# Kernel optimization log

Hardware: AMD Instinct MI355X
Metric: run time of the kernel (lower is better)

The kernel has to match this reference:

```python
import math
import jax, jax.numpy as jnp
from jax import lax

D_MODEL = 1024
BATCH = 2
SEQ = 16384
DEPTH = 4
DEC_BATCH = 32
DEC_SEQ = 32
PAST_LEN = 1024

CHUNK = 64
N_META = 16
N_A_LAYERS = DEPTH // 2
N_B_LAYERS = DEPTH - N_A_LAYERS
SSM_GROUP = 16
N_GROUPS = D_MODEL // SSM_GROUP
SSM_STATE = 64
HEAD_DIM = 64
N_HEADS = D_MODEL // HEAD_DIM
N_KV_HEADS = 4
Q_PER_KV = N_HEADS // N_KV_HEADS
WINDOW = 128
LEFT_CHUNKS = WINDOW // CHUNK
BAND = WINDOW + CHUNK
N_BUCKETS = 32
MAX_DISTANCE = 128
D_FF = ((8 * D_MODEL // 3 + 255) // 256) * 256
EPS = 1e-6
NEG = -1e30


F32 = jnp.float32


def rmsnorm(x, g):
    xf = x.astype(F32)
    y = xf * lax.rsqrt(jnp.mean(xf * xf, axis=-1, keepdims=True) + EPS)
    return (y * g.astype(F32)).astype(x.dtype)


def swiglu(x, w_in, w_out):
    gate, up = jnp.split(x @ w_in, 2, axis=-1)
    return (jax.nn.silu(gate) * up) @ w_out


def s5_discretize(a_re, a_im, log_dt, b_re, b_im):
    a_re = a_re.astype(F32)
    a_im = a_im.astype(F32)
    dt = jnp.exp(log_dt.astype(F32))[:, None]
    mag = jnp.exp(a_re * dt)
    ang = a_im * dt
    abar_re = mag * jnp.cos(ang)
    abar_im = mag * jnp.sin(ang)
    num_re = abar_re - 1.0
    num_im = abar_im
    inv = 1.0 / (a_re * a_re + a_im * a_im)
    f_re = (num_re * a_re + num_im * a_im) * inv
    f_im = (num_im * a_re - num_re * a_im) * inv
    b_re = b_re.astype(F32)
    b_im = b_im.astype(F32)
    bbar_re = f_re[..., None] * b_re - f_im[..., None] * b_im
    bbar_im = f_re[..., None] * b_im + f_im[..., None] * b_re
    return abar_re, abar_im, bbar_re, bbar_im


def _linrec_combine(e1, e2):
    a1r, a1i, b1r, b1i = e1
    a2r, a2i, b2r, b2i = e2
    return (a2r * a1r - a2i * a1i, a2r * a1i + a2i * a1r,
            a2r * b1r - a2i * b1i + b2r, a2r * b1i + a2i * b1r + b2i)


def s5_block(u, h_re, h_im, disc, c_re, c_im, d_skip):
    abar_re, abar_im, bbar_re, bbar_im = disc
    bu_re = jnp.einsum('blgc,gpc->blgp', u, bbar_re)
    bu_im = jnp.einsum('blgc,gpc->blgp', u, bbar_im)
    first_re = abar_re * h_re - abar_im * h_im + bu_re[:, 0]
    first_im = abar_re * h_im + abar_im * h_re + bu_im[:, 0]
    bu_re = bu_re.at[:, 0].set(first_re)
    bu_im = bu_im.at[:, 0].set(first_im)
    a_re = jnp.broadcast_to(abar_re, bu_re.shape)
    a_im = jnp.broadcast_to(abar_im, bu_im.shape)
    _, _, hs_re, hs_im = lax.associative_scan(_linrec_combine, (a_re, a_im, bu_re, bu_im), axis=1)
    y = (jnp.einsum('blgp,gcp->blgc', hs_re, c_re)
         - jnp.einsum('blgp,gcp->blgc', hs_im, c_im) + d_skip * u)
    return y, hs_re[:, -1], hs_im[:, -1]


def s5_scan(u, h_re, h_im, disc, c_re, c_im, d_skip, block):
    bsz, length = u.shape[:2]
    nb = length // block
    ub = jnp.swapaxes(u.reshape(bsz, nb, block, N_GROUPS, SSM_GROUP), 0, 1)

    def step(carry, u_blk):
        y, hr, hi = s5_block(u_blk, carry[0], carry[1], disc, c_re, c_im, d_skip)
        return (hr, hi), y

    (h_re, h_im), ys = lax.scan(step, (h_re, h_im), ub)
    return jnp.swapaxes(ys, 0, 1).reshape(bsz, length, D_MODEL), h_re, h_im


def a_layer(x, h_re, h_im, l, block, ssm, norm_mix, norm_ffn, w_ffn_in, w_ffn_out):
    a_re, a_im, log_dt, b_re, b_im, c_re, c_im, d_skip, w_glu = ssm
    disc = s5_discretize(a_re[l], a_im[l], log_dt[l], b_re[l], b_im[l])
    bsz, length, _ = x.shape
    u = rmsnorm(x, norm_mix[l]).astype(F32).reshape(bsz, length, N_GROUPS, SSM_GROUP)
    y, h_re, h_im = s5_scan(u, h_re.astype(F32), h_im.astype(F32), disc,
                            c_re[l].astype(F32), c_im[l].astype(F32), d_skip[l].astype(F32), block)
    val, gate = jnp.split(jax.nn.gelu(y).astype(x.dtype) @ w_glu[l], 2, axis=-1)
    x = x + val * jax.nn.sigmoid(gate)
    x = x + swiglu(rmsnorm(x, norm_ffn[l]), w_ffn_in[l], w_ffn_out[l])
    return x, h_re, h_im


def shared_kv(x, norm_kv, w_kv, k_norm):
    k, v = jnp.split(rmsnorm(x, norm_kv) @ w_kv, 2, axis=-1)
    k = k.reshape(*x.shape[:-1], N_KV_HEADS, HEAD_DIM)
    v = v.reshape(*x.shape[:-1], N_KV_HEADS, HEAD_DIM)
    return rmsnorm(k, k_norm), v


def rel_bucket(rel):
    half = N_BUCKETS // 2
    max_exact = half // 2
    n = jnp.abs(rel)
    nf = jnp.maximum(n, 1).astype(F32)
    large = max_exact + (jnp.log(nf / max_exact) / math.log(MAX_DISTANCE / max_exact)
                         * (half - max_exact)).astype(jnp.int32)
    large = jnp.minimum(large, half - 1)
    return jnp.where(rel > 0, half, 0) + jnp.where(n < max_exact, n, large)


def rel_bias_lookup(rel, rel_bias):
    b = rel_bias.astype(F32)[rel_bucket(rel)]
    b = b.reshape(*rel.shape, N_KV_HEADS, Q_PER_KV)
    return jnp.moveaxis(b, 1, -1)


def queries(xn, w_q_l, q_norm_l):
    q = (xn @ w_q_l).reshape(*xn.shape[:-1], N_KV_HEADS, Q_PER_KV, HEAD_DIM)
    return rmsnorm(q, q_norm_l).astype(F32) * (HEAD_DIM ** -0.5)


def sink_attention(q, k_meta, v_meta, k, v, bias_meta, bias_band, band_mask, sinks):
    lm = jnp.einsum('...qkgd,mkd->...qkgm', q, k_meta.astype(F32)) + bias_meta
    lb = jnp.einsum('...qkgd,...skd->...qkgs', q, k.astype(F32)) + bias_band
    lb = jnp.where(band_mask, lb, NEG)
    s = sinks.astype(F32).reshape(N_KV_HEADS, Q_PER_KV, 1)
    m = jnp.maximum(jnp.maximum(lm.max(-1, keepdims=True), lb.max(-1, keepdims=True)), s)
    pm = jnp.exp(lm - m)
    pb = jnp.exp(lb - m)
    den = pm.sum(-1, keepdims=True) + pb.sum(-1, keepdims=True) + jnp.exp(s - m)
    out = (jnp.einsum('...qkgm,mkd->...qkgd', pm, v_meta.astype(F32))
           + jnp.einsum('...qkgs,...skd->...qkgd', pb, v.astype(F32)))
    return out / den


def window_attention_prompt(xn, w_q_l, q_norm_l, sinks_l, w_o_l, k_fr, v_fr, k_meta, v_meta, rel_bias):
    bsz, seq, _ = xn.shape
    nc = seq // CHUNK
    q = queries(xn, w_q_l, q_norm_l).reshape(bsz, nc, CHUNK, N_KV_HEADS, Q_PER_KV, HEAD_DIM)
    pad = ((0, 0), (WINDOW, 0), (0, 0), (0, 0))
    kp = jnp.pad(k_fr, pad).reshape(bsz, nc + LEFT_CHUNKS, CHUNK, N_KV_HEADS, HEAD_DIM)
    vp = jnp.pad(v_fr, pad).reshape(bsz, nc + LEFT_CHUNKS, CHUNK, N_KV_HEADS, HEAD_DIM)
    k_band = jnp.concatenate([kp[:, i:i + nc] for i in range(LEFT_CHUNKS + 1)], axis=2)
    v_band = jnp.concatenate([vp[:, i:i + nc] for i in range(LEFT_CHUNKS + 1)], axis=2)
    qi = jnp.arange(CHUNK)
    sj = jnp.arange(BAND)
    bias_band = rel_bias_lookup(sj[None, :] - WINDOW - qi[:, None], rel_bias)
    t = jnp.arange(seq)
    mj = jnp.arange(N_META)
    bias_meta = rel_bias_lookup(mj[None, :] - N_META - t[:, None], rel_bias).reshape(
        nc, CHUNK, N_KV_HEADS, Q_PER_KV, N_META)
    key_chunk = jnp.arange(nc)[:, None] - LEFT_CHUNKS + sj[None, :] // CHUNK
    mask = (key_chunk >= 0)[:, None, None, None, :]
    out = sink_attention(q, k_meta, v_meta, k_band, v_band, bias_meta, bias_band, mask, sinks_l)
    return out.reshape(bsz, seq, N_HEADS * HEAD_DIM).astype(xn.dtype) @ w_o_l


def window_attention_sample(xn, w_q_l, q_norm_l, sinks_l, w_o_l, cache_k, cache_v, k_new, v_new,
                            k_meta, v_meta, rel_bias):
    bsz, ds, _ = xn.shape
    q = queries(xn, w_q_l, q_norm_l)
    k = jnp.concatenate([cache_k.astype(k_new.dtype), k_new], axis=1)
    v = jnp.concatenate([cache_v.astype(v_new.dtype), v_new], axis=1)
    qi = jnp.arange(ds)
    sj = jnp.arange(WINDOW + ds)
    bias_band = rel_bias_lookup(sj[None, :] - WINDOW - qi[:, None], rel_bias)
    t = PAST_LEN + qi
    mj = jnp.arange(N_META)
    bias_meta = rel_bias_lookup(mj[None, :] - N_META - t[:, None], rel_bias)
    out = sink_attention(q, k_meta, v_meta, k, v, bias_meta, bias_band, jnp.asarray(True), sinks_l)
    return out.reshape(bsz, ds, N_HEADS * HEAD_DIM).astype(xn.dtype) @ w_o_l


def setup_inputs(seed: int = 0) -> dict:
    key = jax.random.key(seed)
    k = jax.random.split(key, 28)

    def nrm(kk, shape, scale):
        return jax.random.normal(kk, shape, F32) * scale

    def gain(kk, shape):
        return 1.0 + 0.02 * jax.random.normal(kk, shape, F32)

    na, nb, g, p, c = N_A_LAYERS, N_B_LAYERS, N_GROUPS, SSM_STATE, SSM_GROUP
    hd_all = N_HEADS * HEAD_DIM
    kv_all = N_KV_HEADS * HEAD_DIM
    n_idx = jnp.arange(p, dtype=F32)
    return {
        "x_prompt": nrm(k[0], (BATCH, SEQ, D_MODEL), 1.0),
        "x_sample": nrm(k[1], (DEC_BATCH, DEC_SEQ, D_MODEL), 1.0),
        "state_ssm_re": nrm(k[2], (na, DEC_BATCH, g, p), 0.1),
        "state_ssm_im": nrm(k[3], (na, DEC_BATCH, g, p), 0.1),
        "cache_k": nrm(k[4], (DEC_BATCH, WINDOW, N_KV_HEADS, HEAD_DIM), 1.0),
        "cache_v": nrm(k[5], (DEC_BATCH, WINDOW, N_KV_HEADS, HEAD_DIM), 1.0),
        "meta_tokens": nrm(k[6], (N_META, D_MODEL), 1.0),
        "norm_mix": gain(k[7], (DEPTH, D_MODEL)),
        "norm_ffn": gain(k[8], (DEPTH, D_MODEL)),
        "ssm_a_re": -0.5 + nrm(k[9], (na, g, p), 0.01),
        "ssm_a_im": math.pi * n_idx + nrm(k[10], (na, g, p), 0.01),
        "ssm_log_dt": jax.random.uniform(k[11], (na, g), F32, math.log(1e-3), math.log(1e-1)),
        "ssm_b_re": nrm(k[12], (na, g, p, c), (2 * c) ** -0.5),
        "ssm_b_im": nrm(k[13], (na, g, p, c), (2 * c) ** -0.5),
        "ssm_c_re": nrm(k[14], (na, g, c, p), 2.0 * p ** -0.5),
        "ssm_c_im": nrm(k[15], (na, g, c, p), 2.0 * p ** -0.5),
        "ssm_d": nrm(k[16], (na, g, c), 0.5),
        "w_glu": nrm(k[17], (na, D_MODEL, 2 * D_MODEL), D_MODEL ** -0.5),
        "w_ffn_in": nrm(k[18], (DEPTH, D_MODEL, 2 * D_FF), D_MODEL ** -0.5),
        "w_ffn_out": nrm(k[19], (DEPTH, D_FF, D_MODEL), D_FF ** -0.5),
        "norm_kv": gain(k[20], (D_MODEL,)),
        "w_kv": nrm(k[21], (D_MODEL, 2 * kv_all), D_MODEL ** -0.5),
# ... rest of the reference not shown
```

## Files before the change

kernel.hip:

```cpp
#include <hip/hip_runtime.h>
#include <hip/hip_cooperative_groups.h>
#include <cstdio>
#include <cstdint>
namespace cg = cooperative_groups;

typedef unsigned short bf16_t;
typedef short bf16x8 __attribute__((ext_vector_type(8)));
typedef float f32x4 __attribute__((ext_vector_type(4)));
typedef float f32x16 __attribute__((ext_vector_type(16)));
typedef unsigned u32x4 __attribute__((ext_vector_type(4)));
typedef unsigned u32x2 __attribute__((ext_vector_type(2)));

constexpr int D = 1024, SEQ = 16384, NB = 2, DB = 32, DS = 32, FF = 2816;
constexpr int R_PROMPT = 0, R_SAMPLE = 32768, R_META = 33792, R_REAL = 33808, R_PAD = 34048;
constexpr int NTM = R_PAD / 256;
constexpr int NCH = 2 * 1025 + 64, NCH_PAD = 2304;
constexpr int KROWS = 32768 + 32 * 160 + 16;
constexpr int KS_BASE = 32768, KM_BASE = 32768 + 5120;
constexpr size_t VT_S = (size_t)2 * 4 * 64 * 16384, VT_M = VT_S + (size_t)32 * 4 * 64 * 160;

constexpr size_t O_YP = 0, O_YS = 33554432, O_PRE = O_YS + 1048576, O_PIM = O_PRE + 16384, O_PK = O_PIM + 16384, O_PV = O_PK + 65536,
                 O_SRE = O_PV + 65536, O_SIM = O_SRE + 262144, O_SK = O_SIM + 262144, O_SV = O_SK + 262144, O_END = O_SV + 262144;

constexpr size_t al(size_t x) { return (x + 255) & ~(size_t)255; }
// ... 191 lines not shown

#define XB_TMO      128
#define XB_XCNT(j)  (256  + 64 * (j))
#define XB_XSUB(j)  (1280 + 64 * (j))
#define XB_XGEN(j)  (2304 + 64 * (j))
#define XB_TOP      3328
#define XB_TOPGEN   3392
#define XCD_BAR_WORDS 3456
#define XB_SPIN_CAP (1u << 18)
__device__ __forceinline__ unsigned xb_ld(unsigned* p)              { return __hip_atomic_load(p, __ATOMIC_RELAXED, __HIP_MEMORY_SCOPE_AGENT); }
__device__ __forceinline__ unsigned xb_add(unsigned* p, unsigned v) { return __hip_atomic_fetch_add(p, v, __ATOMIC_RELAXED, __HIP_MEMORY_SCOPE_AGENT); }
__device__ __forceinline__ unsigned xb_xcc_id() { return (unsigned)__builtin_amdgcn_s_getreg((3 << 11) | 20) & 0xFu; }
#define XB_SPIN(cond, bar) do { unsigned _sp = 0; while (cond) { __builtin_amdgcn_s_sleep(1); \
    if ((++_sp & 255u) == 0u) { if (xb_ld(&(bar)[XB_TMO])) break; if (_sp > XB_SPIN_CAP) { atomicAdd(&(bar)[XB_TMO], 1u); break; } } } } while (0)
struct XcdBarrier { unsigned* bar; unsigned x; volatile LAS unsigned* st; };
__device__ __forceinline__ XcdBarrier xcd_barrier_post(unsigned* bar, volatile LAS unsigned* st) {
  XcdBarrier b; b.bar = bar; b.x = xb_xcc_id(); b.st = st;
  if (threadIdx.x == 0) (void)xb_add(&bar[XB_XCNT(b.x)], 1u);
  return b;
}
__device__ __forceinline__ void xcd_barrier_complete(unsigned* bar, unsigned x, unsigned& nloc, unsigned& nx) {
  const unsigned G = gridDim.x * gridDim.y * gridDim.z;
  unsigned sum, cnt, mine, sp = 0u;
  for (;;) {
    sum = 0u; cnt = 0u; mine = 0u;
#pragma unroll
    for (unsigned j = 0; j < 16; ++j) { const unsigned c = xb_ld(&bar[XB_XCNT(j)]); sum += c; cnt += (c > 0u) ? 1u : 0u; mine = (j == x) ? c : mine; }
    if (sum == G) break;
    __builtin_amdgcn_s_sleep(1);
    if ((++sp & 255u) == 0u) { if (xb_ld(&bar[XB_TMO])) break; if (sp > XB_SPIN_CAP) { atomicAdd(&bar[XB_TMO], 1u); break; } }
  }
  nloc = mine > 0u ? mine : 1u; nx = cnt > 0u ? cnt : 1u;
}
__device__ __forceinline__ void xcd_barrier(unsigned char* ws_) {
  XcdBarrier b; b.bar = (unsigned*)(ws_ + W_BAR); b.x = xb_xcc_id(); b.st = (volatile LAS unsigned*)((LAS unsigned char*)shm + XB_LDS_OFF);
  asm volatile("s_waitcnt vmcnt(0)" ::: "memory");
  __syncthreads();
  if (threadIdx.x == 0) {
    unsigned* bar = b.bar;
    __builtin_amdgcn_s_waitcnt(0);
    unsigned nloc = b.st[0], nx = b.st[1];
    if (nloc == 0u) { xcd_barrier_complete(bar, b.x, nloc, nx); b.st[0] = nloc; b.st[1] = nx; }
    const unsigned old = xb_add(&bar[XB_XSUB(b.x)], 1u);
    const unsigned gen = old / nloc;
    if (old + 1u == (gen + 1u) * nloc) {
      __builtin_amdgcn_fence(__ATOMIC_RELEASE, "agent");
      asm volatile("s_waitcnt vmcnt(0)" ::: "memory");
      const unsigned og = xb_add(&bar[XB_TOP], 1u);
      const unsigned tg = og / nx;
      if (og + 1u == (tg + 1u) * nx) xb_add(&bar[XB_TOPGEN], 1u);
      else XB_SPIN(xb_ld(&bar[XB_TOPGEN]) == tg, bar);
      __builtin_amdgcn_fence(__ATOMIC_ACQUIRE, "agent");
      xb_add(&bar[XB_XGEN(b.x)], 1u);
      asm volatile("s_waitcnt vmcnt(0)" ::: "memory");
    } else {
      XB_SPIN(xb_ld(&bar[XB_XGEN(b.x)]) == gen, bar);
      __builtin_amdgcn_fence(__ATOMIC_ACQUIRE, "agent");
      asm volatile("s_waitcnt vmcnt(0)" ::: "memory");
    }
  }
  __syncthreads();
}

__device__ __forceinline__ bool tile_at(long L, int nM, int nN, int& pm, int& pn) {
  const int nwg = nM * nN;
  if (L >= nwg) return false;
  int wgid = (int)L;
  { const int q = nwg / 8, r = nwg % 8, xcd = wgid % 8, off = wgid / 8; wgid = (xcd < r ? xcd * (q + 1) : r * (q + 1) + (xcd - r) * q) + off; }
  const int nig = 8 * nN, gid = wgid / nig, fm = gid * 8, gsz = (nM - fm) < 8 ? (nM - fm) : 8;
  pm = fm + ((wgid % nig) % gsz); pn = (wgid % nig) / gsz;
  return true;
}
__device__ __forceinline__ bool tile_next(int it, int nM, int nN, int& pm, int& pn) { return tile_at((long)it * gdim_o() + bid_o(), nM, nN, pm, pn); }

#define EPI_ROWS_BEGIN \
  const int wid = tid_o() >> 6, lane = tid_o() & 63, wr = wid >> 2, wc = wid & 3, fr = lane & 15, fq = lane >> 4; \
  _Pragma("unroll") for (int ai = 0; ai < 2; ++ai) _Pragma("unroll") for (int m = 0; m < 4; ++m) { \
    const int row = brow + ai * 128 + wr * 64 + m * 16 + fr;
#define EPI_ROWS_END }

enum { G_GLU = 0, G_FFIN = 1, G_RESID = 2, G_QKV = 3, G_S1 = 4, G_S3 = 5 };

template <int MODE>
__device__ __forceinline__ void gemm_phase(const Params& p, const bf16_t* A, int lda, const bf16_t* Bt, int N, int K, int first = 0) {
  const int nM = (MODE == G_S1 || MODE == G_S3) ? NCH_PAD / 256 : NTM, nN = N / 256, nt = K / BK;
  unsigned char* ws = p.ws;
  const int G = gdim_o(), ks = nt / 4, nsplit = (NTM - SPLIT_PM0) * nN * ks, nMw = (MODE == G_RESID) ? SPLIT_PM0 : nM;
  const int nfull_it = (nMw * nN + G - 1) / G;
#pragma unroll 1
  for (int it = 0;; ++it) {
    int pm, pn; bool split = false; int kt0 = 0, ntu = nt, ksi = 0;
    if (MODE == G_RESID && it >= nfull_it) {
      const int u = (it - nfull_it) * G + bid_o();
      if (u >= nsplit) break;
      ksi = u % ks; const int tq = u / ks; pn = tq % nN; pm = SPLIT_PM0 + tq / nN;
      split = true; kt0 = ksi * 4; ntu = 4;
    } else if (!tile_next(it, nMw, nN, pm, pn)) { if (MODE == G_RESID) continue; else break; }
    const int brow = pm * 256, bcol = pn * 256;
    float rsv[8];
    if (MODE == G_FFIN || MODE == G_QKV) {
      const int tid_ = tid_o(), wr_ = (tid_ >> 6) >> 2, fr_ = tid_ & 15;
      const float* rsp = (const float*)(ws + W_RS) + brow + wr_ * 64 + fr_;
#pragma unroll
      for (int q = 0; q < 8; ++q) rsv[q] = rsp[(q >> 2) * 128 + (q & 3) * 16];
    }
    acc_t acc;
    if (MODE == G_S1) { ARow af; af.init((const bf16_t*)(ws + W_UB) + pn * 512, 16384, brow); gemm_mainloop(acc, af, Bt, K, bcol, nt); }
    else if (MODE == G_S3) { AS3 af; af.init((const bf16_t*)(ws + W_UB), (const bf16_t*)(ws + W_HIN), brow, pn); gemm_mainloop(acc, af, Bt, K, bcol, nt); }
    else { ARow af; af.init(A + kt0 * BK, lda, brow); gemm_mainloop(acc, af, Bt + kt0 * BK, K, bcol, ntu); }
    if (MODE == G_GLU) {
      bf16_t* xb = (bf16_t*)(ws + W_XB);
      EPI_ROWS_BEGIN
        bf16_t* xr = xb + (size_t)row * D;
        const int oc = (bcol >> 1) + wc * 32 + fq * 8;
        f32x4 x0, x1;
        if (first & 1) { const float* xs = xsrc_ptr(p, row); x0 = xs ? *(const f32x4*)(xs + oc) : (f32x4){0.f, 0.f, 0.f, 0.f}; x1 = xs ? *(const f32x4*)(xs + oc + 4) : (f32x4){0.f, 0.f, 0.f, 0.f}; }
        else { const u32x4 raw = *(const u32x4*)(xr + oc); x0 = unpack4((u32x2){raw.x, raw.y}); x1 = unpack4((u32x2){raw.z, raw.w}); }
#pragma unroll
        for (int j = 0; j < 4; ++j) { x0[j] += acc[ai][0][m][0][j] * sigmoidf_(acc[ai][1][m][0][j]); x1[j] += acc[ai][0][m][1][j] * sigmoidf_(acc[ai][1][m][1][j]); }
        u32x4 o; o.x = cvt_pk_bf16(x0[0], x0[1]); o.y = cvt_pk_bf16(x0[2], x0[3]); o.z = cvt_pk_bf16(x1[0], x1[1]); o.w = cvt_pk_bf16(x1[2], x1[3]);
        *(u32x4*)(xr + oc) = o;
      EPI_ROWS_END
    } else if (MODE == G_FFIN) {
      bf16_t* hb = (bf16_t*)(ws + W_HB); const float* rs = (const float*)(ws + W_RS);
      EPI_ROWS_BEGIN
        const float s = rsv[ai * 4 + m];
        const int oc = (bcol >> 1) + wc * 32 + fq * 8;
        float hv[8];
#pragma unroll
        for (int n = 0; n < 2; ++n)
#pragma unroll
          for (int j = 0; j < 4; ++j) { const float gt = acc[ai][0][m][n][j] * s, up = acc[ai][1][m][n][j] * s; hv[n * 4 + j] = gt * sigmoidf_(gt) * up; }
        u32x4 o; o.x = cvt_pk_bf16(hv[0], hv[1]); o.y = cvt_pk_bf16(hv[2], hv[3]); o.z = cvt_pk_bf16(hv[4], hv[5]); o.w = cvt_pk_bf16(hv[6], hv[7]);
        *(u32x4*)(hb + (size_t)row * FF + oc) = o;
      EPI_ROWS_END
    } else if (MODE == G_RESID) {
      bf16_t* xb = (bf16_t*)(ws + W_XB);
      EPI_ROWS_BEGIN
        bf16_t* xr = xb + (size_t)row * D;
#pragma unroll
        for (int bj = 0; bj < 2; ++bj)
#pragma unroll
          for (int n = 0; n < 2; ++n) {
            const int oc = bcol + bj * 128 + wc * 32 + n * 16 + fq * 4;
            if (split) {
              *(f32x4*)((float*)(ws + W_PART) + ((size_t)ksi * SPLIT_ROWS + (row - SPLIT_ROW0)) * D + oc) = acc[ai][bj][m][n];
            } else {
              f32x4 x = unpack4(*(const u32x2*)(xr + oc));
              x += acc[ai][bj][m][n];
              if (first & 2) *(f32x4*)(xrow_ptr(p, row) + oc) = x;
              else { u32x2 o; o.x = cvt_pk_bf16(x[0], x[1]); o.y = cvt_pk_bf16(x[2], x[3]); *(u32x2*)(xr + oc) = o; }
            }
          }
      EPI_ROWS_END
    } else if (MODE == G_QKV) {
      bf16_t* qb = (bf16_t*)(ws + W_UB); float* kv = (float*)(ws + W_KVRAW); const float* rs = (const float*)(ws + W_RS);
      EPI_ROWS_BEGIN
        const float s = rsv[ai * 4 + m];
#pragma unroll
        for (int bj = 0; bj < 2; ++bj)
#pragma unroll
          for (int n = 0; n < 2; ++n) {
            const int oc = bcol + bj * 128 + wc * 32 + n * 16 + fq * 4;
            const f32x4 v = acc[ai][bj][m][n] * s;
            if (bcol < 1024) { u32x2 o; o.x = cvt_pk_bf16(v[0], v[1]); o.y = cvt_pk_bf16(v[2], v[3]); *(u32x2*)(qb + (size_t)row * D + oc) = o; }
            else *(f32x4*)(kv + (size_t)row * 512 + (oc - 1024)) = v;
          }
      EPI_ROWS_END
    } else if (MODE == G_S1) {
      float* sb = (float*)(ws + W_SB);
      EPI_ROWS_BEGIN
#pragma unroll
        for (int bj = 0; bj < 2; ++bj)
#pragma unroll
          for (int n = 0; n < 2; ++n) {
            const int oc = bcol + bj * 128 + wc * 32 + n * 16 + fq * 4;
            *(f32x4*)(sb + (size_t)row * 8192 + oc) = acc[ai][bj][m][n];
          }
      EPI_ROWS_END
    } else if (MODE == G_S3) {
      bf16_t* yg = (bf16_t*)(ws + W_YG);
      EPI_ROWS_BEGIN
        const bool valid = row < NCH && row != 1025;
        const int tr = chunk_row(row);
        if (valid) {
#pragma unroll
          for (int bj = 0; bj < 2; ++bj)
#pragma unroll
            for (int n = 0; n < 2; ++n) {
              const int t = bj * 8 + wc * 2 + n;
              const f32x4 v = acc[ai][bj][m][n];
              u32x2 o; o.x = cvt_pk_bf16(gelu_tanh(v[0]), gelu_tanh(v[1])); o.y = cvt_pk_bf16(gelu_tanh(v[2]), gelu_tanh(v[3]));
              *(u32x2*)(yg + (size_t)(tr + t) * D + pn * 16 + fq * 4) = o;
            }
        }
      EPI_ROWS_END
    }
    __builtin_amdgcn_s_barrier();
  }
}

__device__ __forceinline__ int perm32(int rho) { return 8 * ((rho & 15) >> 2) + 4 * (rho >> 4) + (rho & 3); }
__device__ __forceinline__ int srccol(int np, int mode, int Nh) {
  if (mode == 0) return np;
  const int t256 = np >> 8, r = np & 255, bj = r >> 7, r128 = r & 127, out = t256 * 128 + (r128 & ~31) + perm32(r128 & 31);
  return bj ? Nh + out : out;
}
__device__ __forceinline__ void transpose_tile(const float* W, int K, int N, bf16_t* Wt, int np0, int k0, int mode, int Nh, const float* gain) {
  float* tile = (float*)shm;
  const int tid = tid_o(), c4 = tid & 63, r0 = tid >> 6;
  const int sc = srccol(np0 + c4 * 4, mode, Nh);
  f32x4 v[8];
#pragma unroll
  for (int q = 0; q < 8; ++q) v[q] = *(const f32x4*)(W + (size_t)(k0 + r0 + q * 8) * N + sc);
#pragma unroll
  for (int q = 0; q < 8; ++q) { const int r = r0 + q * 8; const float g = gain ? gain[k0 + r] : 1.f; float* t = tile + r * 257 + c4 * 4; t[0] = v[q].x * g; t[1] = v[q].y * g; t[2] = v[q].z * g; t[3] = v[q].w * g; }
  __syncthreads();
#pragma unroll
  for (int q = 0; q < 4; ++q) {
    const int e = tid + q * 512, n = e & 255, ks = e >> 8;
    const float* s = tile + (ks * 8) * 257 + n;
    u32x4 o; o.x = cvt_pk_bf16(s[0], s[257]); o.y = cvt_pk_bf16(s[2 * 257], s[3 * 257]); o.z = cvt_pk_bf16(s[4 * 257], s[5 * 257]); o.w = cvt_pk_bf16(s[6 * 257], s[7 * 257]);
    *(u32x4*)(Wt + (size_t)(np0 + n) * K + k0 + ks * 8) = o;
  }
  __syncthreads();
}

__device__ __forceinline__ void weights_phase(const Params& p) {
  unsigned char* ws = p.ws;
  const int total = 2 * 128 + 4 * 352 + 4 * 176 + 64 + 32 + 64 + 2 * 64;
  unsigned* qctr = (unsigned*)(ws + W_BAR) + 3600;
  volatile LAS int* qslot = (volatile LAS int*)((LAS unsigned char*)shm + XB_LDS_OFF + 8);
  for (;;) {
    __syncthreads();
    if (tid_o() == 0) *qslot = (int)__hip_atomic_fetch_add(qctr, 1u, __ATOMIC_RELAXED, __HIP_MEMORY_SCOPE_AGENT);
    __syncthreads();
    const int t = *qslot;
    if (t >= total) break;
    int r = t; const float* W; int K, N, mode = 0, Nh = 0; const float* gain = nullptr; bf16_t* dst;
    if (r < 256) { const int l = r / 128; r -= l * 128; W = p.in[17] + (size_t)l * 1024 * 2048; K = 1024; N = 2048; mode = 1; Nh = 1024; dst = (bf16_t*)(ws + W_WGLU) + (size_t)l * 2048 * 1024; }
    else if ((r -= 256) < 1408) { const int l = r / 352; r -= l * 352; W = p.in[18] + (size_t)l * 1024 * 5632; K = 1024; N = 5632; mode = 1; Nh = FF; gain = p.in[8] + l * D; dst = (bf16_t*)(ws + W_WIN) + (size_t)l * 5632 * 1024; }
    else if ((r -= 1408) < 704) { const int l = r / 176; r -= l * 176; W = p.in[19] + (size_t)l * FF * 1024; K = FF; N = 1024; dst = (bf16_t*)(ws + W_WOUT) + (size_t)l * 1024 * FF; }
    else if ((r -= 704) < 64) { W = p.in[23]; K = 1024; N = 1024; gain = p.in[7] + 2 * D; dst = (bf16_t*)(ws + W_WQKV); }
    else if ((r -= 64) < 32) { W = p.in[21]; K = 1024; N = 512; gain = p.in[20]; dst = (bf16_t*)(ws + W_WQKV) + (size_t)1024 * 1024; }
    else if ((r -= 32) < 64) { W = p.in[23] + (size_t)1024 * 1024; K = 1024; N = 1024; gain = p.in[7] + 3 * D; dst = (bf16_t*)(ws + W_WQKV) + (size_t)1536 * 1024; }
    else { r -= 64; const int l = r / 64; r -= l * 64; W = p.in[26] + (size_t)l * 1024 * 1024; K = 1024; N = 1024; dst = (bf16_t*)(ws + W_WO) + (size_t)l * 1024 * 1024; }
    const int nkt = K / 64, kt = r % nkt, nb = r / nkt;
    transpose_tile(W, K, N, dst, nb * 256, kt * 64, mode, Nh, gain);
  }
}

__device__ __forceinline__ void s5_matrices(const Params& p, int l, int g) {
  float* L = (float*)shm;
  float* apr = L;
  float* api = apr + 64 * 17;
  float* bbr = api + 64 * 17;
  float* bbi = bbr + 1024;
  float* ccr = bbi + 1024;
  float* cci = ccr + 1024;
  float* fre = cci + 1024;
  float* fim = fre + 64;
  float* Kv = fim + 64;
  const int tid = tid_o();
  unsigned char* ws = p.ws;
  const size_t lg = (size_t)l * 64 + g;
  if (tid < 64) {
    const int pp = tid;
    const double dt = exp((double)p.in[11][lg]);
    const double are = p.in[9][lg * 64 + pp], aim = p.in[10][lg * 64 + pp];
    const double mg = exp(are * dt), an = aim * dt, br = mg * cos(an), bi = mg * sin(an);
    { double pr = 1.0, pi = 0.0;
      for (int j = 0; j <= 16; ++j) { apr[pp * 17 + j] = (float)pr; api[pp * 17 + j] = (float)pi; const double t = pr * br - pi * bi; pi = pr * bi + pi * br; pr = t; } }
    const double nr = br - 1.0, ni = bi, inv = 1.0 / (are * are + aim * aim);
    fre[pp] = (float)((nr * are + ni * aim) * inv); fim[pp] = (float)((ni * are - nr * aim) * inv);
    float* a16 = (float*)(ws + W_A16) + (lg * 64 + pp) * 2;
    a16[0] = apr[pp * 17 + 16]; a16[1] = api[pp * 17 + 16];
  }
  __syncthreads();
  for (int e = tid; e < 1024; e += 512) {
    const int pp = e >> 4;
    const float br = p.in[12][lg * 1024 + e], bi = p.in[13][lg * 1024 + e];
    bbr[e] = fre[pp] * br - fim[pp] * bi; bbi[e] = fre[pp] * bi + fim[pp] * br;
// ... 413 lines not shown
#pragma unroll
        for (int r = 0; r < 16; ++r) {
          const int key = 8 * (r >> 2) + 4 * hh + (r & 3);
          float v;
          if (t == 0) {
            if (r < 8) { int rel = key - 16 - (tpos + ql); rel = rel < -191 ? -191 : rel; v = sc[t][r] + lh[rel]; } else v = -1e30f;
          } else {
            const int rel = sj0 + (t - 1) * 32 + key - 128 - qi;
            v = sc[t][r] + lh[rel];
          }
          sc[t][r] = v; mx = fmaxf(mx, v);
        }
      }
    }
    mx = fmaxf(mx, shx(mx, 32, lane));
    float sum = 0.f;
#pragma unroll
    for (int t = 0; t < 7; ++t) {
      if (t <= nt_band) {
#pragma unroll
        for (int r = 0; r < 16; ++r) { const float e = __builtin_amdgcn_exp2f(sc[t][r] - mx); sc[t][r] = e; sum += e; }
      }
    }
    sum += shx(sum, 32, lane);
    const float inv = 1.f / (sum + __builtin_amdgcn_exp2f(sink - mx));
    f32x16 o0 = {0.f, 0.f, 0.f, 0.f, 0.f, 0.f, 0.f, 0.f, 0.f, 0.f, 0.f, 0.f, 0.f, 0.f, 0.f, 0.f}, o1 = o0;
#pragma unroll
    for (int t = 0; t < 7; ++t) {
      if (t <= nt_band) {
#pragma unroll
        for (int s = 0; s < 2; ++s) {
          if (t == 0 && s == 1) continue;
          u32x4 pa; pa.x = cvt_pk_bf16(sc[t][8 * s + 0] * inv, sc[t][8 * s + 1] * inv); pa.y = cvt_pk_bf16(sc[t][8 * s + 2] * inv, sc[t][8 * s + 3] * inv);
          pa.z = cvt_pk_bf16(sc[t][8 * s + 4] * inv, sc[t][8 * s + 5] * inv); pa.w = cvt_pk_bf16(sc[t][8 * s + 6] * inv, sc[t][8 * s + 7] * inv);
          const bf16x8 pf = __builtin_bit_cast(bf16x8, pa);
          const bf16x8 b0 = *(const LAS bf16x8*)(kl + AT_KV + t * 4096 + s * 2048), b1 = *(const LAS bf16x8*)(kl + AT_KV + t * 4096 + s * 2048 + 1024);
          o0 = __builtin_amdgcn_mfma_f32_32x32x16_bf16(pf, b0, o0, 0, 0, 0);
          o1 = __builtin_amdgcn_mfma_f32_32x32x16_bf16(pf, b1, o1, 0, 0, 0);
        }
      }
    }
#pragma unroll
    for (int r = 0; r < 16; ++r) {
      const int q = 8 * (r >> 2) + 4 * hh + (r & 3);
      bf16_t* op = ao + (size_t)(qrow0 + q) * D + head * 64 + ql;
      op[0] = f2bf(o0[r]); op[32] = f2bf(o1[r]);
    }
  }
  asm volatile("s_waitcnt vmcnt(0)" ::: "memory");
  __syncthreads();
}

__global__ void __launch_bounds__(512) fwd_megakernel(Params p) {
  cg::grid_group grid = cg::this_grid();
  unsigned char* ws = p.ws;
  volatile LAS unsigned* xst = (volatile LAS unsigned*)((LAS unsigned char*)shm + XB_LDS_OFF);
  if (threadIdx.x < 4) xst[threadIdx.x] = 0u;
  __syncthreads();
  (void)xcd_barrier_post((unsigned*)(ws + W_BAR), xst);
  for (int it = bid_o(); it < 128; it += gdim_o()) s5_matrices(p, it >> 6, it & 63);
  weights_phase(p);
  cache_phase(p);
  norm_phase<0>(p, p.in[7], 0);
  if (p.ws == nullptr) grid.sync();
  xcd_barrier(p.ws);
#pragma unroll 1
  for (int l = 0; l < 4; ++l) {
    if (l < 2) {
      if (l == 1) { norm_phase<1>(p, p.in[7] + D, 11); xcd_barrier(p.ws); }
      gemm_phase<G_S1>(p, nullptr, 0, (const bf16_t*)(ws + W_BS1) + (size_t)l * 8192 * 512, 8192, 512);
      xcd_barrier(p.ws);
      if (PROBE == 9) { gemm_phase<G_S1>(p, nullptr, 0, (const bf16_t*)(ws + W_BS1) + (size_t)l * 8192 * 512, 8192, 512); xcd_barrier(p.ws); }
      s2_phase(p, l);
      xcd_barrier(p.ws);
      if (PROBE == 3) { s2_phase(p, l); xcd_barrier(p.ws); s2_phase(p, l); xcd_barrier(p.ws); }
      gemm_phase<G_S3>(p, nullptr, 0, (const bf16_t*)(ws + W_BS3) + (size_t)l * 16384 * 384, 16384, 384);
      xcd_barrier(p.ws);
      if (PROBE == 10) { gemm_phase<G_S3>(p, nullptr, 0, (const bf16_t*)(ws + W_BS3) + (size_t)l * 16384 * 384, 16384, 384); xcd_barrier(p.ws); }
      gemm_phase<G_GLU>(p, (const bf16_t*)(ws + W_YG), D, (const bf16_t*)(ws + W_WGLU) + (size_t)l * 2048 * 1024, 2048, 1024, l == 0);
      xcd_barrier(p.ws);
    } else {
      norm_phase<2>(p, nullptr, 11);
      xcd_barrier(p.ws);
      if (l == 2) gemm_phase<G_QKV>(p, (const bf16_t*)(ws + W_XB), D, (const bf16_t*)(ws + W_WQKV), 1536, 1024);
      else gemm_phase<G_QKV>(p, (const bf16_t*)(ws + W_XB), D, (const bf16_t*)(ws + W_WQKV) + (size_t)1536 * 1024, 1024, 1024);
      xcd_barrier(p.ws);
      if (l == 2) { kvfin_phase(p); xcd_barrier(p.ws); }
      attn_phase(p, l - 2);
      xcd_barrier(p.ws);
      if (PROBE == 4) { attn_phase(p, l - 2); xcd_barrier(p.ws); attn_phase(p, l - 2); xcd_barrier(p.ws); }
      gemm_phase<G_RESID>(p, (const bf16_t*)(ws + W_YG), D, (const bf16_t*)(ws + W_WO) + (size_t)(l - 2) * 1024 * 1024, 1024, 1024);
      xcd_barrier(p.ws);
    }
    norm_phase<2>(p, nullptr, l < 2 ? 0 : 4);
    xcd_barrier(p.ws);
    gemm_phase<G_FFIN>(p, (const bf16_t*)(ws + W_XB), D, (const bf16_t*)(ws + W_WIN) + (size_t)l * 5632 * 1024, 5632, 1024);
    xcd_barrier(p.ws);
    if (PROBE == 1) { gemm_phase<G_FFIN>(p, (const bf16_t*)(ws + W_XB), D, (const bf16_t*)(ws + W_WIN) + (size_t)l * 5632 * 1024, 5632, 1024); xcd_barrier(p.ws); }
    if (PROBE == 2) { for (int q = 0; q < 10; ++q) xcd_barrier(p.ws); }
    gemm_phase<G_RESID>(p, (const bf16_t*)(ws + W_HB), FF, (const bf16_t*)(ws + W_WOUT) + (size_t)l * 1024 * FF, 1024, FF, l == 3 ? 2 : 0);
    xcd_barrier(p.ws);
  }
  norm_phase<3>(p, nullptr, 11);
}

extern "C" void kernel_launch(void* const* d_in, const int* in_sizes, int n_in, void* d_out, int out_size, void* d_ws, size_t ws_size, hipStream_t stream) {
  static int grid_blocks = 0;
  if (grid_blocks == 0) {
    if (n_in != 28 || (size_t)out_size != O_END || ws_size < W_END) { fprintf(stderr, "kernel_launch: unexpected shapes (n_in %d out %d ws %zu need %zu)\n", n_in, out_size, ws_size, (size_t)W_END); grid_blocks = -1; return; }
    int dev = 0, cus = 0, per_cu = 0;
    hipGetDevice(&dev);
    hipDeviceGetAttribute(&cus, hipDeviceAttributeMultiprocessorCount, dev);
    if (hipFuncSetAttribute((const void*)fwd_megakernel, hipFuncAttributeMaxDynamicSharedMemorySize, LDS_BYTES) != hipSuccess) { fprintf(stderr, "kernel_launch: hipFuncSetAttribute failed\n"); }
    hipOccupancyMaxActiveBlocksPerMultiprocessor(&per_cu, (const void*)fwd_megakernel, 512, LDS_BYTES);
    if (per_cu < 1) { fprintf(stderr, "kernel_launch: occupancy query says %d blocks/CU\n", per_cu); per_cu = 1; }
    (void)hipGetLastError();
    grid_blocks = cus;
  }
  if (grid_blocks < 0) return;
  if (hipMemsetAsync((char*)d_ws + W_BAR, 0, 4096 * 4, stream) != hipSuccess) { fprintf(stderr, "kernel_launch: memset failed\n"); return; }
  Params p{};
  for (int i = 0; i < 28; ++i) p.in[i] = (const float*)d_in[i];
  p.out = (float*)d_out; p.ws = (unsigned char*)d_ws;
  void* args[] = {&p};
  hipError_t e = hipLaunchCooperativeKernel((const void*)fwd_megakernel, dim3(grid_blocks), dim3(512), args, LDS_BYTES, stream);
  if (e != hipSuccess) fprintf(stderr, "cooperative launch failed: %s (grid %d)\n", hipGetErrorString(e), grid_blocks);
}
```

Baseline: 3.900 ms.

## Stream tiles through persistent GEMM loop, prefetching next tile during current tile's tail

Pulls the per-mode epilogue out into a shared helper and adds a streaming persistent GEMM variant. In the new variant, each workgroup prefetches the first k-slices of its next output tile into LDS while it finishes the current tile's mainloop, so the pipeline does not drain and refill between tiles. The QKV and FFN-in projections switch to this variant. It assumes K is a multiple of 2*BK, and the barrier choreography (uneven wr-dependent BARs) risks deadlock or LDS races if it is wrong.

```diff
diff --git a/kernel.hip b/kernel.hip
--- a/kernel.hip
+++ b/kernel.hip
@@ -297,6 +297,99 @@
 enum { G_GLU = 0, G_FFIN = 1, G_RESID = 2, G_QKV = 3, G_S1 = 4, G_S3 = 5 };
 
 template <int MODE>
+__device__ __forceinline__ void gemm_epilogue(const Params& p, acc_t& acc, int brow, int bcol, int pn, bool split, int ksi, int first, const float (&rsv)[8]) {
+  unsigned char* ws = p.ws;
+    if (MODE == G_GLU) {
+      bf16_t* xb = (bf16_t*)(ws + W_XB);
+      EPI_ROWS_BEGIN
+        bf16_t* xr = xb + (size_t)row * D;
+        const int oc = (bcol >> 1) + wc * 32 + fq * 8;
+        f32x4 x0, x1;
+        if (first & 1) { const float* xs = xsrc_ptr(p, row); x0 = xs ? *(const f32x4*)(xs + oc) : (f32x4){0.f, 0.f, 0.f, 0.f}; x1 = xs ? *(const f32x4*)(xs + oc + 4) : (f32x4){0.f, 0.f, 0.f, 0.f}; }
+        else { const u32x4 raw = *(const u32x4*)(xr + oc); x0 = unpack4((u32x2){raw.x, raw.y}); x1 = unpack4((u32x2){raw.z, raw.w}); }
+#pragma unroll
+        for (int j = 0; j < 4; ++j) { x0[j] += acc[ai][0][m][0][j] * sigmoidf_(acc[ai][1][m][0][j]); x1[j] += acc[ai][0][m][1][j] * sigmoidf_(acc[ai][1][m][1][j]); }
+        u32x4 o; o.x = cvt_pk_bf16(x0[0], x0[1]); o.y = cvt_pk_bf16(x0[2], x0[3]); o.z = cvt_pk_bf16(x1[0], x1[1]); o.w = cvt_pk_bf16(x1[2], x1[3]);
+        *(u32x4*)(xr + oc) = o;
+      EPI_ROWS_END
+    } else if (MODE == G_FFIN) {
+      bf16_t* hb = (bf16_t*)(ws + W_HB); const float* rs = (const float*)(ws + W_RS);
+      EPI_ROWS_BEGIN
+        const float s = rsv[ai * 4 + m];
+        const int oc = (bcol >> 1) + wc * 32 + fq * 8;
+        float hv[8];
+#pragma unroll
+        for (int n = 0; n < 2; ++n)
+#pragma unroll
+          for (int j = 0; j < 4; ++j) { const float gt = acc[ai][0][m][n][j] * s, up = acc[ai][1][m][n][j] * s; hv[n * 4 + j] = gt * sigmoidf_(gt) * up; }
+        u32x4 o; o.x = cvt_pk_bf16(hv[0], hv[1]); o.y = cvt_pk_bf16(hv[2], hv[3]); o.z = cvt_pk_bf16(hv[4], hv[5]); o.w = cvt_pk_bf16(hv[6], hv[7]);
+        *(u32x4*)(hb + (size_t)row * FF + oc) = o;
+      EPI_ROWS_END
+    } else if (MODE == G_RESID) {
+      bf16_t* xb = (bf16_t*)(ws + W_XB);
+      EPI_ROWS_BEGIN
+        bf16_t* xr = xb + (size_t)row * D;
+#pragma unroll
+        for (int bj = 0; bj < 2; ++bj)
+#pragma unroll
+          for (int n = 0; n < 2; ++n) {
+            const int oc = bcol + bj * 128 + wc * 32 + n * 16 + fq * 4;
+            if (split) {
+              *(f32x4*)((float*)(ws + W_PART) + ((size_t)ksi * SPLIT_ROWS + (row - SPLIT_ROW0)) * D + oc) = acc[ai][bj][m][n];
+            } else {
+              f32x4 x = unpack4(*(const u32x2*)(xr + oc));
+              x += acc[ai][bj][m][n];
+              if (first & 2) *(f32x4*)(xrow_ptr(p, row) + oc) = x;
+              else { u32x2 o; o.x = cvt_pk_bf16(x[0], x[1]); o.y = cvt_pk_bf16(x[2], x[3]); *(u32x2*)(xr + oc) = o; }
+            }
+          }
+      EPI_ROWS_END
+    } else if (MODE == G_QKV) {
+      bf16_t* qb = (bf16_t*)(ws + W_UB); float* kv = (float*)(ws + W_KVRAW); const float* rs = (const float*)(ws + W_RS);
+      EPI_ROWS_BEGIN
+        const float s = rsv[ai * 4 + m];
+#pragma unroll
+        for (int bj = 0; bj < 2; ++bj)
+#pragma unroll
+          for (int n = 0; n < 2; ++n) {
+            const int oc = bcol + bj * 128 + wc * 32 + n * 16 + fq * 4;
+            const f32x4 v = acc[ai][bj][m][n] * s;
+            if (bcol < 1024) { u32x2 o; o.x = cvt_pk_bf16(v[0], v[1]); o.y = cvt_pk_bf16(v[2], v[3]); *(u32x2*)(qb + (size_t)row * D + oc) = o; }
+            else *(f32x4*)(kv + (size_t)row * 512 + (oc - 1024)) = v;
+          }
+      EPI_ROWS_END
+    } else if (MODE == G_S1) {
+      float* sb = (float*)(ws + W_SB);
+      EPI_ROWS_BEGIN
+#pragma unroll
+        for (int bj = 0; bj < 2; ++bj)
+#pragma unroll
+          for (int n = 0; n < 2; ++n) {
+            const int oc = bcol + bj * 128 + wc * 32 + n * 16 + fq * 4;
+            *(f32x4*)(sb + (size_t)row * 8192 + oc) = acc[ai][bj][m][n];
+          }
+      EPI_ROWS_END
+    } else if (MODE == G_S3) {
+      bf16_t* yg = (bf16_t*)(ws + W_YG);
+      EPI_ROWS_BEGIN
+        const bool valid = row < NCH && row != 1025;
+        const int tr = chunk_row(row);
+        if (valid) {
+#pragma unroll
+          for (int bj = 0; bj < 2; ++bj)
+#pragma unroll
+            for (int n = 0; n < 2; ++n) {
+              const int t = bj * 8 + wc * 2 + n;
+              const f32x4 v = acc[ai][bj][m][n];
+              u32x2 o; o.x = cvt_pk_bf16(gelu_tanh(v[0]), gelu_tanh(v[1])); o.y = cvt_pk_bf16(gelu_tanh(v[2]), gelu_tanh(v[3]));
+              *(u32x2*)(yg + (size_t)(tr + t) * D + pn * 16 + fq * 4) = o;
+            }
+        }
+      EPI_ROWS_END
+    }
+}
+
+template <int MODE>
 __device__ __forceinline__ void gemm_phase(const Params& p, const bf16_t* A, int lda, const bf16_t* Bt, int N, int K, int first = 0) {
   const int nM = (MODE == G_S1 || MODE == G_S3) ? NCH_PAD / 256 : NTM, nN = N / 256, nt = K / BK;
   unsigned char* ws = p.ws;
@@ -323,96 +416,90 @@
     if (MODE == G_S1) { ARow af; af.init((const bf16_t*)(ws + W_UB) + pn * 512, 16384, brow); gemm_mainloop(acc, af, Bt, K, bcol, nt); }
     else if (MODE == G_S3) { AS3 af; af.init((const bf16_t*)(ws + W_UB), (const bf16_t*)(ws + W_HIN), brow, pn); gemm_mainloop(acc, af, Bt, K, bcol, nt); }
     else { ARow af; af.init(A + kt0 * BK, lda, brow); gemm_mainloop(acc, af, Bt + kt0 * BK, K, bcol, ntu); }
-    if (MODE == G_GLU) {
-      bf16_t* xb = (bf16_t*)(ws + W_XB);
-      EPI_ROWS_BEGIN
-        bf16_t* xr = xb + (size_t)row * D;
-        const int oc = (bcol >> 1) + wc * 32 + fq * 8;
-        f32x4 x0, x1;
-        if (first & 1) { const float* xs = xsrc_ptr(p, row); x0 = xs ? *(const f32x4*)(xs + oc) : (f32x4){0.f, 0.f, 0.f, 0.f}; x1 = xs ? *(const f32x4*)(xs + oc + 4) : (f32x4){0.f, 0.f, 0.f, 0.f}; }
-        else { const u32x4 raw = *(const u32x4*)(xr + oc); x0 = unpack4((u32x2){raw.x, raw.y}); x1 = unpack4((u32x2){raw.z, raw.w}); }
-#pragma unroll
-        for (int j = 0; j < 4; ++j) { x0[j] += acc[ai][0][m][0][j] * sigmoidf_(acc[ai][1][m][0][j]); x1[j] += acc[ai][0][m][1][j] * sigmoidf_(acc[ai][1][m][1][j]); }
-        u32x4 o; o.x = cvt_pk_bf16(x0[0], x0[1]); o.y = cvt_pk_bf16(x0[2], x0[3]); o.z = cvt_pk_bf16(x1[0], x1[1]); o.w = cvt_pk_bf16(x1[2], x1[3]);
-        *(u32x4*)(xr + oc) = o;
-      EPI_ROWS_END
-    } else if (MODE == G_FFIN) {
-      bf16_t* hb = (bf16_t*)(ws + W_HB); const float* rs = (const float*)(ws + W_RS);
-      EPI_ROWS_BEGIN
-        const float s = rsv[ai * 4 + m];
-        const int oc = (bcol >> 1) + wc * 32 + fq * 8;
-        float hv[8];
-#pragma unroll
-        for (int n = 0; n < 2; ++n)
-#pragma unroll
-          for (int j = 0; j < 4; ++j) { const float gt = acc[ai][0][m][n][j] * s, up = acc[ai][1][m][n][j] * s; hv[n * 4 + j] = gt * sigmoidf_(gt) * up; }
-        u32x4 o; o.x = cvt_pk_bf16(hv[0], hv[1]); o.y = cvt_pk_bf16(hv[2], hv[3]); o.z = cvt_pk_bf16(hv[4], hv[5]); o.w = cvt_pk_bf16(hv[6], hv[7]);
-        *(u32x4*)(hb + (size_t)row * FF + oc) = o;
-      EPI_ROWS_END
-    } else if (MODE == G_RESID) {
-      bf16_t* xb = (bf16_t*)(ws + W_XB);
-      EPI_ROWS_BEGIN
-        bf16_t* xr = xb + (size_t)row * D;
-#pragma unroll
-        for (int bj = 0; bj < 2; ++bj)
-#pragma unroll
-          for (int n = 0; n < 2; ++n) {
-            const int oc = bcol + bj * 128 + wc * 32 + n * 16 + fq * 4;
-            if (split) {
-              *(f32x4*)((float*)(ws + W_PART) + ((size_t)ksi * SPLIT_ROWS + (row - SPLIT_ROW0)) * D + oc) = acc[ai][bj][m][n];
-            } else {
-              f32x4 x = unpack4(*(const u32x2*)(xr + oc));
-              x += acc[ai][bj][m][n];
-              if (first & 2) *(f32x4*)(xrow_ptr(p, row) + oc) = x;
-              else { u32x2 o; o.x = cvt_pk_bf16(x[0], x[1]); o.y = cvt_pk_bf16(x[2], x[3]); *(u32x2*)(xr + oc) = o; }
-            }
-          }
-      EPI_ROWS_END
-    } else if (MODE == G_QKV) {
-      bf16_t* qb = (bf16_t*)(ws + W_UB); float* kv = (float*)(ws + W_KVRAW); const float* rs = (const float*)(ws + W_RS);
-      EPI_ROWS_BEGIN
-        const float s = rsv[ai * 4 + m];
-#pragma unroll
-        for (int bj = 0; bj < 2; ++bj)
-#pragma unroll
-          for (int n = 0; n < 2; ++n) {
-            const int oc = bcol + bj * 128 + wc * 32 + n * 16 + fq * 4;
-            const f32x4 v = acc[ai][bj][m][n] * s;
-            if (bcol < 1024) { u32x2 o; o.x = cvt_pk_bf16(v[0], v[1]); o.y = cvt_pk_bf16(v[2], v[3]); *(u32x2*)(qb + (size_t)row * D + oc) = o; }
-            else *(f32x4*)(kv + (size_t)row * 512 + (oc - 1024)) = v;
-          }
-      EPI_ROWS_END
-    } else if (MODE == G_S1) {
-      float* sb = (float*)(ws + W_SB);
-      EPI_ROWS_BEGIN
-#pragma unroll
-        for (int bj = 0; bj < 2; ++bj)
-#pragma unroll
-          for (int n = 0; n < 2; ++n) {
-            const int oc = bcol + bj * 128 + wc * 32 + n * 16 + fq * 4;
-            *(f32x4*)(sb + (size_t)row * 8192 + oc) = acc[ai][bj][m][n];
-          }
-      EPI_ROWS_END
-    } else if (MODE == G_S3) {
-      bf16_t* yg = (bf16_t*)(ws + W_YG);
-      EPI_ROWS_BEGIN
-        const bool valid = row < NCH && row != 1025;
-        const int tr = chunk_row(row);
-        if (valid) {
-#pragma unroll
-          for (int bj = 0; bj < 2; ++bj)
-#pragma unroll
-            for (int n = 0; n < 2; ++n) {
-              const int t = bj * 8 + wc * 2 + n;
-              const f32x4 v = acc[ai][bj][m][n];
-              u32x2 o; o.x = cvt_pk_bf16(gelu_tanh(v[0]), gelu_tanh(v[1])); o.y = cvt_pk_bf16(gelu_tanh(v[2]), gelu_tanh(v[3]));
-              *(u32x2*)(yg + (size_t)(tr + t) * D + pn * 16 + fq * 4) = o;
-            }
-        }
-      EPI_ROWS_END
-    }
+    gemm_epilogue<MODE>(p, acc, brow, bcol, pn, split, ksi, first, rsv);
     __builtin_amdgcn_s_barrier();
   }
+}
+
+template <int MODE>
+__device__ __forceinline__ void gemm_phase_stream(const Params& p, const bf16_t* A, int lda, const bf16_t* Bt, int N, int K) {
+  const int nM = NTM, nN = N / 256, nt = K / BK;
+  unsigned char* ws = p.ws;
+  LAS unsigned char* lds = (LAS unsigned char*)shm;
+  const int tid = tid_o(), wid = __builtin_amdgcn_readfirstlane(tid >> 6), lane = tid & 63, wr = wid >> 2, wc = wid & 3, fr = lane & 15, fq = lane >> 4;
+  unsigned voffA[2], voffB[2];
+#pragma unroll
+  for (int i = 0; i < 2; ++i) { int R, C; stage_rc(tid * 16 + i * 8192, R, C); voffA[i] = (unsigned)(R * lda + C) * 2u; voffB[i] = (unsigned)(R * K + C) * 2u; }
+  const size_t kstep = (size_t)(BK * 2);
+  const size_t hstepA = (size_t)HALF * lda * 2, hstepB = (size_t)HALF * K * 2;
+  const unsigned ldsw = (unsigned)wid * 1024u;
+  const int aoff = lds_byte(wr * 64 + fr, fq * 8), boff = lds_byte(wc * 32 + fr, fq * 8);
+#define SA(b, h) (((b) * 2 + (h)) * HTB)
+#define SB(b, h) ((4 + (b) * 2 + (h)) * HTB)
+#define STG(bufoff, gbase, voff) do { _Pragma("unroll") for (int _i = 0; _i < 2; ++_i) \
+    __builtin_amdgcn_global_load_lds((const unsigned*)((const char*)(gbase) + (voff)[_i]), (LAS unsigned*)(lds + (bufoff) + ldsw + _i * 8192), 16, 0, 0); } while (0)
+  int cpm, cpn, npm, npn, ui = 0;
+  if (!tile_next(0, nM, nN, cpm, cpn)) return;
+  acc_t acc;
+#pragma unroll
+  for (int a = 0; a < 2; ++a)
+#pragma unroll
+    for (int b = 0; b < 2; ++b)
+#pragma unroll
+      for (int m = 0; m < 4; ++m)
+#pragma unroll
+        for (int n = 0; n < 2; ++n) acc[a][b][m][n] = (f32x4){0.f, 0.f, 0.f, 0.f};
+  bf16x8 At[4][2], B0[2][2], B1[2][2];
+  float rsv[8];
+  const float* rsb = (const float*)(ws + W_RS) + wr * 64 + fr;
+#pragma unroll
+  for (int q = 0; q < 8; ++q) rsv[q] = rsb[cpm * 256 + (q >> 2) * 128 + (q & 3) * 16];
+  const char* cA = (const char*)A + (size_t)cpm * 2 * hstepA; const char* cB = (const char*)Bt + (size_t)cpn * 2 * hstepB;
+  STG(SB(0, 0), cB, voffB); STG(SB(0, 1), cB + hstepB, voffB); STG(SA(0, 0), cA, voffA); STG(SA(0, 1), cA + hstepA, voffA);
+  if (wr == 1) BAR;
+  WAIT_V(2); BAR;
+  STG(SB(1, 0), cB + kstep, voffB); STG(SA(1, 0), cA + kstep, voffA); STG(SB(1, 1), cB + hstepB + kstep, voffB);
+  WAIT_V(6); BAR;
+#pragma unroll 1
+  for (;;) {
+    const bool has_next = tile_next(ui + 1, nM, nN, npm, npn);
+    const char* nA = has_next ? (const char*)A + (size_t)npm * 2 * hstepA : cA; const char* nB = has_next ? (const char*)Bt + (size_t)npn * 2 * hstepB : cB;
+#pragma unroll 1
+    for (int t = 0; t < nt; t += 2) {
+      const bool last = (t == nt - 2);
+      const char* a1 = cA + (size_t)(t + 1) * kstep;
+      const char* a2 = last ? nA : cA + (size_t)(t + 2) * kstep; const char* b2 = last ? nB : cB + (size_t)(t + 2) * kstep;
+      const char* a3 = a2 + kstep; const char* b3 = b2 + kstep;
+      LDB(B0, 0, 0); LDB(B1, 0, 1); SCHED; LDA(At, 0, 0); STG(SA(1, 1), a1 + hstepA, voffA);
+      WAIT_V(8); WAIT_L(0); BAR; MMA(0, 0, At, B0); MMA(0, 1, At, B1); BAR; SCHED;
+      LDA(At, 0, 1); STG(SB(0, 0), b2, voffB); STG(SB(0, 1), b2 + hstepB, voffB); STG(SA(0, 0), a2, voffA);
+      WAIT_V(8); WAIT_L(0); BAR; MMA(1, 0, At, B0); MMA(1, 1, At, B1); BAR; SCHED;
+      LDB(B0, 1, 0); LDB(B1, 1, 1); SCHED; LDA(At, 1, 0); STG(SA(0, 1), a2 + hstepA, voffA);
+      WAIT_V(8); WAIT_L(0); BAR; MMA(0, 0, At, B0); MMA(0, 1, At, B1); BAR; SCHED;
+      LDA(At, 1, 1); STG(SB(1, 0), b3, voffB); STG(SB(1, 1), b3 + hstepB, voffB); STG(SA(1, 0), a3, voffA);
+      WAIT_V(8); WAIT_L(0); BAR; MMA(1, 0, At, B0); MMA(1, 1, At, B1); BAR; SCHED;
+    }
+    if (wr == 0) BAR;
+    gemm_epilogue<MODE>(p, acc, cpm * 256, cpn * 256, cpn, false, 0, 0, rsv);
+    if (!has_next) break;
+#pragma unroll
+    for (int a = 0; a < 2; ++a)
+#pragma unroll
+      for (int b = 0; b < 2; ++b)
+#pragma unroll
+        for (int m = 0; m < 4; ++m)
+#pragma unroll
+          for (int n = 0; n < 2; ++n) acc[a][b][m][n] = (f32x4){0.f, 0.f, 0.f, 0.f};
+    cpm = npm; cpn = npn; cA = nA; cB = nB; ++ui;
+#pragma unroll
+    for (int q = 0; q < 8; ++q) rsv[q] = rsb[cpm * 256 + (q >> 2) * 128 + (q & 3) * 16];
+    if (wr == 1) BAR;
+  }
+  WAIT_V(0);
+  BAR;
+#undef SA
+#undef SB
+#undef STG
 }
 
 __device__ __forceinline__ int perm32(int rho) { return 8 * ((rho & 15) >> 2) + 4 * (rho >> 4) + (rho & 3); }
@@ -992,8 +1079,8 @@
     } else {
       norm_phase<2>(p, nullptr, 11);
       xcd_barrier(p.ws);
-      if (l == 2) gemm_phase<G_QKV>(p, (const bf16_t*)(ws + W_XB), D, (const bf16_t*)(ws + W_WQKV), 1536, 1024);
-      else gemm_phase<G_QKV>(p, (const bf16_t*)(ws + W_XB), D, (const bf16_t*)(ws + W_WQKV) + (size_t)1536 * 1024, 1024, 1024);
+      if (l == 2) gemm_phase_stream<G_QKV>(p, (const bf16_t*)(ws + W_XB), D, (const bf16_t*)(ws + W_WQKV), 1536, 1024);
+      else gemm_phase_stream<G_QKV>(p, (const bf16_t*)(ws + W_XB), D, (const bf16_t*)(ws + W_WQKV) + (size_t)1536 * 1024, 1024, 1024);
       xcd_barrier(p.ws);
       if (l == 2) { kvfin_phase(p); xcd_barrier(p.ws); }
       attn_phase(p, l - 2);
@@ -1004,9 +1091,9 @@
     }
     norm_phase<2>(p, nullptr, l < 2 ? 0 : 4);
     xcd_barrier(p.ws);
-    gemm_phase<G_FFIN>(p, (const bf16_t*)(ws + W_XB), D, (const bf16_t*)(ws + W_WIN) + (size_t)l * 5632 * 1024, 5632, 1024);
+    gemm_phase_stream<G_FFIN>(p, (const bf16_t*)(ws + W_XB), D, (const bf16_t*)(ws + W_WIN) + (size_t)l * 5632 * 1024, 5632, 1024);
     xcd_barrier(p.ws);
-    if (PROBE == 1) { gemm_phase<G_FFIN>(p, (const bf16_t*)(ws + W_XB), D, (const bf16_t*)(ws + W_WIN) + (size_t)l * 5632 * 1024, 5632, 1024); xcd_barrier(p.ws); }
+    if (PROBE == 1) { gemm_phase_stream<G_FFIN>(p, (const bf16_t*)(ws + W_XB), D, (const bf16_t*)(ws + W_WIN) + (size_t)l * 5632 * 1024, 5632, 1024); xcd_barrier(p.ws); }
     if (PROBE == 2) { for (int q = 0; q < 10; ++q) xcd_barrier(p.ws); }
     gemm_phase<G_RESID>(p, (const bf16_t*)(ws + W_HB), FF, (const bf16_t*)(ws + W_WOUT) + (size_t)l * 1024 * FF, 1024, FF, l == 3 ? 2 : 0);
     xcd_barrier(p.ws);
```

New measurement: 3.818 ms. -2.1%, faster.
